# Performance work log

Hardware: AMD Instinct MI355X
Metric: run time of the kernel (lower is better)

## Reference

```python
import math
import jax
import jax.numpy as jnp
from jax import lax

D_MODEL = 2048
BATCH = 1
SEQ = 8192
DEPTH = 4

GRID_W = 64
CTX_LEN = 256
D_MIX = D_MODEL
LRU_W = D_MIX // 2
LRU_HEADS = 4
LRU_HEAD_DIM = LRU_W // LRU_HEADS
LRU_CONV = 4
LRU_C = 8.0
HY_W = D_MIX - LRU_W
HY_CONV = 3
HY_EMB = 33
HY_BANDS = (HY_EMB - 1) // 2
HY_ORDER_DIM = 64
HY_TARGET = 1e-2
HY_FAST_DECAY_PCT = 0.3
HY_SLOW_DECAY_PCT = 1.5
HY_MAX_DECAY = math.log(HY_TARGET) / HY_FAST_DECAY_PCT
HY_MIN_DECAY = math.log(HY_TARGET) / HY_SLOW_DECAY_PCT
IN_COLS = 2 * LRU_W + 3 * HY_W
D_FF = 5632
N_MOD = 9
EPS = 1e-6


def rms_norm(x, g):
    xf = x.astype(jnp.float32)
    y = xf * lax.rsqrt(jnp.mean(xf * xf, axis=-1, keepdims=True) + EPS)
    return (y * g.astype(jnp.float32)).astype(x.dtype)


def modulate(x, g, shift, scale):
    return rms_norm(x, g) * (1 + scale) + shift


def swiglu(u, wg, wu, wd):
    return (jax.nn.silu(u @ wg) * (u @ wu)) @ wd


def ffn_sublayer(h, mod, g, wg, wu, wd):
    shift, scale, gate = mod
    return h + 0.5 * gate * swiglu(modulate(h, g, shift, scale), wg, wu, wd)


def dw_conv(u, w, b):
    K = w.shape[0]
    L = u.shape[1]
    left = (K - 1) // 2
    up = jnp.pad(u, ((0, 0), (left, K - 1 - left), (0, 0)))
    out = b
    for k in range(K):
        out = out + up[:, k:k + L] * w[k]
    return out


def to_col_major(u):
    B, N, C = u.shape
    rows = N // GRID_W
    return u.reshape(B, rows, GRID_W, C).transpose(0, 2, 1, 3).reshape(B, N, C)


def from_col_major(u):
    B, N, C = u.shape
    rows = N // GRID_W
    return u.reshape(B, GRID_W, rows, C).transpose(0, 2, 1, 3).reshape(B, N, C)


def _lin_combine(left, right):
    a1, b1 = left
    a2, b2 = right
    return a1 * a2, a2 * b1 + b2


def rglru_coeffs(xc, wa, ba, wx, bx, lam):
    B, L, _ = xc.shape
    xf = xc.astype(jnp.float32)
    xh = xf.reshape(B, L, LRU_HEADS, LRU_HEAD_DIM)
    r = jax.nn.sigmoid(jnp.einsum('blhd,hde->blhe', xh, wa.astype(jnp.float32)).reshape(B, L, LRU_W) + ba)
    i = jax.nn.sigmoid(jnp.einsum('blhd,hde->blhe', xh, wx.astype(jnp.float32)).reshape(B, L, LRU_W) + bx)
    log_a = -LRU_C * r * jax.nn.softplus(-lam.astype(jnp.float32))
    a = jnp.exp(log_a)
    b = jnp.sqrt(-jnp.expm1(2.0 * log_a)) * (i * xf)
    return a, b


def linear_scan(a, b, h0, reverse):
    A, Bc = lax.associative_scan(_lin_combine, (a, b), axis=1, reverse=reverse)
    if h0 is None:
        return Bc
    return A * h0[:, None, :] + Bc


def bidir_rglru(cv_ctx, cv_lat, wa, ba, wx, bx, lam, need_ctx):
    h_lat = []
    h_ctx = []
    for d in range(2):
        rev = d == 1
        a_c, b_c = rglru_coeffs(cv_ctx, wa[d], ba[d], wx[d], bx[d], lam[d])
        hc = linear_scan(a_c, b_c, None, rev)
        h0 = hc[:, 0] if rev else hc[:, -1]
        a_l, b_l = rglru_coeffs(cv_lat, wa[d], ba[d], wx[d], bx[d], lam[d])
        h_lat.append(linear_scan(a_l, b_l, h0, rev))
        h_ctx.append(hc)
    lat = h_lat[0] + h_lat[1]
    ctx = (h_ctx[0] + h_ctx[1]) if need_ctx else None
    return lat, ctx


def hyena_filters(L, w1, b1, w2, b2, w3, b3, w4, b4, freq):
    f32 = jnp.float32
    t = jnp.linspace(0.0, 1.0, L, dtype=f32)[:, None]
    w = 2.0 * math.pi * jnp.arange(L, dtype=f32) / L
    f = jnp.linspace(1e-4, HY_BANDS - 1, HY_BANDS, dtype=f32)
    ang = w[:, None] * f[None, :]
    z = jnp.concatenate([t, jnp.cos(ang), -jnp.sin(ang)], axis=-1)
    fr = freq.astype(f32)
    h = jnp.sin(fr * (z @ w1.astype(f32) + b1.astype(f32)))
    h = jnp.sin(fr * (h @ w2.astype(f32) + b2.astype(f32)))
    h = jnp.sin(fr * (h @ w3.astype(f32) + b3.astype(f32)))
    k = h @ w4.astype(f32) + b4.astype(f32)
    deltas = jnp.abs(jnp.linspace(HY_MIN_DECAY, HY_MAX_DECAY, HY_W, dtype=f32))
    decay = jnp.exp(-t * deltas[None, :])
    k_fwd = k[:, :HY_W] * decay
    k_bwd = k[:, HY_W:] * decay
    k_full = jnp.concatenate([k_fwd, jnp.zeros((1, HY_W), f32), k_bwd[:0:-1]], axis=0)
    return k_full / jnp.sum(jnp.abs(k_full), axis=0, keepdims=True)


def long_conv(v, k_full, bias):
    L = v.shape[1]
    vf = v.astype(jnp.float32)
    V = jnp.fft.rfft(vf, n=2 * L, axis=1)
    K = jnp.fft.rfft(k_full, n=2 * L, axis=0)
    y = jnp.fft.irfft(V * K[None], n=2 * L, axis=1)[:, :L]
    return (y + vf * bias.astype(jnp.float32)).astype(v.dtype)


def hyena(proj, conv_w, conv_b, k_full, bias):
    z = dw_conv(proj, conv_w, conv_b)
    x0, x1, v = jnp.split(z, 3, axis=-1)
    return long_conv(v * x1, k_full, bias) * x0


def merge_groups(h_lru, yr, y_hy, out_g, w_out):
    lru = h_lru.astype(yr.dtype) * jax.nn.gelu(yr)
    lru = rms_norm(lru, out_g[:LRU_W])
    hy = rms_norm(y_hy, out_g[LRU_W:])
    return jnp.concatenate([lru, hy], axis=-1) @ w_out


def setup_inputs(seed: int = 0) -> dict:
    key = jax.random.key(seed)
    keys = jax.random.split(key, 33)
    f32 = jnp.float32

    def nrm(i, shape, scale):
        return jax.random.normal(keys[i], shape, f32) * scale

    lam_u = jax.random.uniform(keys[19], (DEPTH, 2, LRU_W), f32, 0.9, 0.999)
    lam_s = lam_u ** (1.0 / LRU_C)
    lam = jnp.log(lam_s) - jnp.log1p(-lam_s)
    return {
        'x': nrm(0, (BATCH, SEQ, D_MODEL), 1.0),
        'c': nrm(1, (BATCH, D_MODEL), 1.0),
        'ctx': nrm(2, (BATCH, CTX_LEN, D_MODEL), 1.0),
        'c_ctx': nrm(3, (D_MODEL,), 1.0),
        'ada_w': nrm(4, (DEPTH, D_MODEL, N_MOD * D_MODEL), 0.5 * D_MODEL ** -0.5),
        'ada_b': nrm(5, (DEPTH, N_MOD * D_MODEL), 0.02),
        'norm_g': 1.0 + nrm(6, (DEPTH, 3, D_MODEL), 0.02),
        'ffn_wg': nrm(7, (DEPTH, 2, D_MODEL, D_FF), D_MODEL ** -0.5),
        'ffn_wu': nrm(8, (DEPTH, 2, D_MODEL, D_FF), D_MODEL ** -0.5),
        'ffn_wd': nrm(9, (DEPTH, 2, D_FF, D_MODEL), D_FF ** -0.5),
        'w_in': nrm(10, (DEPTH, D_MODEL, IN_COLS), D_MODEL ** -0.5),
        'w_out': nrm(11, (DEPTH, D_MIX, D_MODEL), D_MIX ** -0.5),
        'out_g': 1.0 + nrm(12, (DEPTH, D_MIX), 0.02),
        'lru_conv_w': nrm(13, (DEPTH, LRU_CONV, LRU_W), LRU_CONV ** -0.5),
        'lru_conv_b': nrm(14, (DEPTH, LRU_W), 0.02),
        'lru_wa': nrm(15, (DEPTH, 2, LRU_HEADS, LRU_HEAD_DIM, LRU_HEAD_DIM), LRU_HEAD_DIM ** -0.5),
        'lru_ba': nrm(16, (DEPTH, 2, LRU_W), 0.02),
        'lru_wx': nrm(17, (DEPTH, 2, LRU_HEADS, LRU_HEAD_DIM, LRU_HEAD_DIM), LRU_HEAD_DIM ** -0.5),
        'lru_bx': nrm(18, (DEPTH, 2, LRU_W), 0.02),
        'lru_lam': lam,
        'hy_conv_w': nrm(20, (DEPTH, HY_CONV, 3 * HY_W), HY_CONV ** -0.5),
        'hy_conv_b': nrm(21, (DEPTH, 3 * HY_W), 0.02),
        'hy_bias': nrm(22, (DEPTH, HY_W), 1.0),
        'filt_w1': nrm(23, (DEPTH, HY_EMB, HY_ORDER_DIM), HY_EMB ** -0.5),
        'filt_b1': nrm(24, (DEPTH, HY_ORDER_DIM), 0.1),
        'filt_w2': nrm(25, (DEPTH, HY_ORDER_DIM, HY_ORDER_DIM), HY_ORDER_DIM ** -0.5),
        'filt_b2': nrm(26, (DEPTH, HY_ORDER_DIM), 0.1),
        'filt_w3': nrm(27, (DEPTH, HY_ORDER_DIM, HY_ORDER_DIM), HY_ORDER_DIM ** -0.5),
        'filt_b3': nrm(28, (DEPTH, HY_ORDER_DIM), 0.1),
        'filt_w4': nrm(29, (DEPTH, HY_ORDER_DIM, 2 * HY_W), HY_ORDER_DIM ** -0.5),
        'filt_b4': nrm(30, (DEPTH, 2 * HY_W), 0.1),
        'filt_freq': 1.0 + nrm(31, (DEPTH, HY_ORDER_DIM), 0.02),
        'final_g': 1.0 + nrm(32, (D_MODEL,), 0.02),
    }


def reference(x, c, ctx, c_ctx, ada_w, ada_b, norm_g, ffn_wg, ffn_wu, ffn_wd, w_in, w_out, out_g,
              lru_conv_w, lru_conv_b, lru_wa, lru_ba, lru_wx, lru_bx, lru_lam,
              hy_conv_w, hy_conv_b, hy_bias, filt_w1, filt_b1, filt_w2, filt_b2, filt_w3, filt_b3,
              filt_w4, filt_b4, filt_freq, final_g):
    n_lat = x.shape[1]
    n_ctx = ctx.shape[1]
    silu_lat = jax.nn.silu(c)[:, None, :]
    silu_ctx = jax.nn.silu(c_ctx)[None, None, :]
    xl = x
    xc = ctx
    for l in range(DEPTH):
        last = l == DEPTH - 1
        col_major = l % 2 == 1
        mod_l = jnp.split(silu_lat @ ada_w[l] + ada_b[l], N_MOD, axis=-1)
        mod_c = jnp.split(silu_ctx @ ada_w[l] + ada_b[l], N_MOD, axis=-1)
        filt = (filt_w1[l], filt_b1[l], filt_w2[l], filt_b2[l], filt_w3[l], filt_b3[l],
                filt_w4[l], filt_b4[l], filt_freq[l])

        xl = ffn_sublayer(xl, mod_l[0:3], norm_g[l, 0], ffn_wg[l, 0], ffn_wu[l, 0], ffn_wd[l, 0])
        xc = ffn_sublayer(xc, mod_c[0:3], norm_g[l, 0], ffn_wg[l, 0], ffn_wu[l, 0], ffn_wd[l, 0])

        ul = modulate(xl, norm_g[l, 1], mod_l[3], mod_l[4])
        uc = modulate(xc, norm_g[l, 1], mod_c[3], mod_c[4])
        if col_major:
            ul = to_col_major(ul)
        pl = ul @ w_in[l]
        pc = uc @ (w_in[l][:, :LRU_W] if last else w_in[l])

        cv_l = dw_conv(pl[..., :LRU_W], lru_conv_w[l], lru_conv_b[l])
        cv_c = dw_conv(pc[..., :LRU_W], lru_conv_w[l], lru_conv_b[l])
        h_lat, h_ctx = bidir_rglru(cv_c, cv_l, lru_wa[l], lru_ba[l], lru_wx[l], lru_bx[l], lru_lam[l], not last)

        k_lat = hyena_filters(n_lat, *filt)
        y_hy_l = hyena(pl[..., 2 * LRU_W:], hy_conv_w[l], hy_conv_b[l], k_lat, hy_bias[l])
        y_lat = merge_groups(h_lat, pl[..., LRU_W:2 * LRU_W], y_hy_l, out_g[l], w_out[l])
        if col_major:
            y_lat = from_col_major(y_lat)
        xl = xl + mod_l[5] * y_lat

        xl = ffn_sublayer(xl, mod_l[6:9], norm_g[l, 2], ffn_wg[l, 1], ffn_wu[l, 1], ffn_wd[l, 1])

        if not last:
            k_ctx = hyena_filters(n_ctx, *filt)
            y_hy_c = hyena(pc[..., 2 * LRU_W:], hy_conv_w[l], hy_conv_b[l], k_ctx, hy_bias[l])
            y_ctx = merge_groups(h_ctx, pc[..., LRU_W:2 * LRU_W], y_hy_c, out_g[l], w_out[l])
            xc = xc + mod_c[5] * y_ctx
            xc = ffn_sublayer(xc, mod_c[6:9], norm_g[l, 2], ffn_wg[l, 1], ffn_wu[l, 1], ffn_wd[l, 1])

    return rms_norm(xl, final_g)
```

## Files before the change

### kernel.hip

```cpp
#include <hip/hip_runtime.h>
#include <cstdio>
#include <cstdint>

#ifndef MK_ONE_LAUNCH
#define MK_ONE_LAUNCH 1
#endif

#define GAS __attribute__((address_space(1)))
#define LAS __attribute__((address_space(3)))
typedef unsigned short bf16;
typedef unsigned v4u __attribute__((ext_vector_type(4)));
typedef unsigned v2u __attribute__((ext_vector_type(2)));
typedef float f32x4 __attribute__((ext_vector_type(4)));
typedef float f32x2 __attribute__((ext_vector_type(2)));
typedef short bf16x8 __attribute__((ext_vector_type(8)));
typedef _Float16 xh;
typedef _Float16 h4 __attribute__((ext_vector_type(4)));
typedef _Float16 h8 __attribute__((ext_vector_type(8)));

constexpr int D = 2048, SEQ = 8192, CTX = 256, MROWS = SEQ + CTX, DEPTH = 4, DFF = 5632;
constexpr int LRU_W = 1024, HY_W = 1024, IN_COLS = 5120, NMODC = 9 * D;
constexpr int GRID_W = 64, GRID_R = SEQ / GRID_W;
constexpr int FFTN = 16384, SPEC_PITCH = 8200;
constexpr float EPS = 1e-6f;
// ... 490 lines not shown
__device__ __forceinline__ float bf_hi(float x) { return __builtin_bit_cast(float, f2bf(x) << 16); }
__device__ __forceinline__ void pro_w4p(const Args& a, int gtid, int nthr) {
    for (int e = gtid; e < DEPTH * 64 * 4 * 64; e += nthr) {
        const int lane = e & 63, s_ = (e >> 6) & 3, cb = (e >> 8) & 63, l = e >> 14, i = lane & 31, h = lane >> 5;
        const float* w4 = a.in[I_FW4] + (size_t)l * 64 * 2048 + 32 * cb + i;
        unsigned hi[4], lo[4];
#pragma unroll
        for (int jj = 0; jj < 4; ++jj) { float v[2], vh[2], vl[2];
#pragma unroll
            for (int q = 0; q < 2; ++q) { const int j = 2 * jj + q, f = 32 * (s_ >> 1) + 16 * (s_ & 1) + 8 * (j >> 2) + 4 * h + (j & 3); v[q] = w4[(size_t)f * 2048]; vh[q] = bf_hi(v[q]); vl[q] = v[q] - vh[q]; }
            hi[jj] = f2bf(vh[0]) | (f2bf(vh[1]) << 16); lo[jj] = f2bf(vl[0]) | (f2bf(vl[1]) << 16); }
        v4u* dst = (v4u*)(a.ws + WS_W4P) + ((size_t)((l * 64 + cb) * 4 + s_) * 2) * 64 + lane;
        dst[0] = (v4u){hi[0], hi[1], hi[2], hi[3]}; dst[64] = (v4u){lo[0], lo[1], lo[2], lo[3]};
    }
}
__device__ __forceinline__ void pro_mods_wave(const Args& a, const LAS float* sl, const LAS float* sc, int widx, int nw, int lane) {
    const int cq = lane & 7, kp = lane >> 3;
    for (int it = widx; it < DEPTH * (NMODC / 32); it += nw) {
        const int l = it / (NMODC / 32), c0 = (it % (NMODC / 32)) * 32 + 4 * cq;
        const float* wp = a.in[I_ADAW] + ((size_t)l * D + kp) * NMODC + c0;
        f32x4 al = {0.f, 0.f, 0.f, 0.f}, ac = {0.f, 0.f, 0.f, 0.f};
#pragma unroll 16
        for (int kk = 0; kk < D / 8; ++kk) { const f32x4 w = *(const f32x4*)(wp + (size_t)kk * 8 * NMODC); const float s1 = sl[kp + 8 * kk], s2 = sc[kp + 8 * kk]; al += w * s1; ac += w * s2; }
#pragma unroll
        for (int j = 0; j < 4; ++j) {
#pragma unroll
            for (int o = 8; o < 64; o <<= 1) { al[j] += __shfl_xor(al[j], o); ac[j] += __shfl_xor(ac[j], o); } }
        if (lane < 8) { const f32x4 bb = *(const f32x4*)(a.in[I_ADAB] + (size_t)l * NMODC + c0);
            *(f32x4*)((float*)(a.ws + WS_MODS) + ((size_t)l * 2 + 0) * NMODC + c0) = al + bb; *(f32x4*)((float*)(a.ws + WS_MODS) + ((size_t)l * 2 + 1) * NMODC + c0) = ac + bb; }
    }
}
__device__ __forceinline__ void pro_filters(const Args& a, int bid, int nb, int wave, int lane, bool do_norm) {
    const int i = lane & 31, h = lane >> 5;
    for (int it = wave * nb + bid; it < DEPTH * 264; it += 8 * nb) {
        const int l = it / 264, q = it % 264, Lsel = q >= 256 ? 1 : 0, tile = Lsel ? q - 256 : q;
        const int L = Lsel ? CTX : SEQ, t = tile * 32 + i;
        const float tt = (float)t / (float)(L - 1), wv = 6.283185307179586f * (float)t / (float)L;
        const float* w1 = a.in[I_FW1] + l * 33 * 64; const float* b1 = a.in[I_FB1] + l * 64;
        const float* w2 = a.in[I_FW2] + l * 64 * 64; const float* b2 = a.in[I_FB2] + l * 64;
        const float* w3 = a.in[I_FW3] + l * 64 * 64; const float* b3 = a.in[I_FB3] + l * 64;
        const float* b4 = a.in[I_FB4] + l * 2048; const float* fr = a.in[I_FREQ] + l * 64;
        f32x16 c0, c1, d0, d1;
#pragma unroll
        for (int r = 0; r < 16; ++r) { c0[r] = b1[accrow(r, h)]; c1[r] = b1[32 + accrow(r, h)]; }
        float w1a[17], w1b[17];
        { int i1 = i; asm volatile("" : "+v"(i1));
#pragma unroll
          for (int s_ = 0; s_ < 17; ++s_) { const int k = 2 * s_ + h; w1a[s_] = k < 33 ? w1[k * 64 + i1] : 0.f; w1b[s_] = k < 33 ? w1[k * 64 + 32 + i1] : 0.f; } }
        __builtin_amdgcn_sched_barrier(0);
#pragma unroll
        for (int s_ = 0; s_ < 17; ++s_) {
            const int k = 2 * s_ + h; float z;
            if (s_ == 0) { z = h ? __cosf(wv * 1e-4f) : tt; }
            else { const int b = (k - 1) & 15; const float f = 1e-4f + (float)b * ((15.0f - 1e-4f) / 15.0f); z = (k <= 16) ? __cosf(wv * f) : -__sinf(wv * f); if (k > 32) z = 0.f; }
            c0 = __builtin_amdgcn_mfma_f32_32x32x2f32(w1a[s_], z, c0, 0, 0, 0); c1 = __builtin_amdgcn_mfma_f32_32x32x2f32(w1b[s_], z, c1, 0, 0, 0);
        }
#pragma unroll
        for (int r = 0; r < 16; ++r) { const int j = accrow(r, h); c0[r] = __sinf(fr[j] * c0[r]); c1[r] = __sinf(fr[32 + j] * c1[r]); }
#pragma unroll 1
        for (int layer = 0; layer < 2; ++layer) {
            const float* w = layer ? w3 : w2; const float* b = layer ? b3 : b2;
            int ii = i; asm volatile("" : "+v"(ii));
#pragma unroll
            for (int r = 0; r < 16; ++r) { d0[r] = b[accrow(r, h)]; d1[r] = b[32 + accrow(r, h)]; }
#pragma unroll
            for (int q4 = 0; q4 < 4; ++q4) {
                float wa[8], wb[8];
#pragma unroll
                for (int r = 0; r < 8; ++r) { const int kk = 32 * (q4 >> 1) + accrow(8 * (q4 & 1) + r, h); wa[r] = w[kk * 64 + ii]; wb[r] = w[kk * 64 + 32 + ii]; }
                __builtin_amdgcn_sched_barrier(0);
#pragma unroll
                for (int r = 0; r < 8; ++r) { const float cv = (q4 >> 1) ? c1[8 * (q4 & 1) + r] : c0[8 * (q4 & 1) + r]; d0 = __builtin_amdgcn_mfma_f32_32x32x2f32(wa[r], cv, d0, 0, 0, 0); d1 = __builtin_amdgcn_mfma_f32_32x32x2f32(wb[r], cv, d1, 0, 0, 0); }
                __builtin_amdgcn_sched_barrier(0);
            }
#pragma unroll
            for (int r = 0; r < 16; ++r) { const int j = accrow(r, h); c0[r] = __sinf(fr[j] * d0[r]); c1[r] = __sinf(fr[32 + j] * d1[r]); }
        }
        bf16x8 Bh[4], Bl[4];
#pragma unroll
        for (int s_ = 0; s_ < 4; ++s_) {
            unsigned wh[4], wl[4];
#pragma unroll
            for (int jj = 0; jj < 4; ++jj) { float v[2], vh[2];
#pragma unroll
                for (int q2 = 0; q2 < 2; ++q2) { const int r = 8 * (s_ & 1) + 2 * jj + q2; v[q2] = (s_ >> 1) ? c1[r] : c0[r]; vh[q2] = bf_hi(v[q2]); }
                wh[jj] = f2bf(vh[0]) | (f2bf(vh[1]) << 16); wl[jj] = f2bf(v[0] - vh[0]) | (f2bf(v[1] - vh[1]) << 16); }
            Bh[s_] = __builtin_bit_cast(bf16x8, (v4u){wh[0], wh[1], wh[2], wh[3]}); Bl[s_] = __builtin_bit_cast(bf16x8, (v4u){wl[0], wl[1], wl[2], wl[3]});
        }
        float* kT = Lsel ? (float*)(a.ws + WS_KTC) + (size_t)l * 2048 * CTX : (float*)(a.ws + WS_KT8) + (size_t)l * 2048 * SEQ;
        float* nrm = (float*)(a.ws + WS_NORM) + (size_t)(l * 2 + Lsel) * 2048;
        const v4u* w4p = (const v4u*)(a.ws + WS_W4P) + (size_t)l * 64 * 4 * 2 * 64 + lane;
        v4u nA[8]; float nbias[16];
        { const int cb = (it * 5) & 63;
#pragma unroll
          for (int q = 0; q < 8; ++q) nA[q] = w4p[(size_t)(cb * 8 + q) * 64];
#pragma unroll
          for (int r = 0; r < 16; ++r) nbias[r] = b4[32 * cb + accrow(r, h)]; }
#pragma unroll 1
        for (int cb_ = 0; cb_ < 64; ++cb_) {
            const int cb = (cb_ + it * 5) & 63;
            bf16x8 Ah[4], Al[4];
#pragma unroll
            for (int s_ = 0; s_ < 4; ++s_) { Ah[s_] = __builtin_bit_cast(bf16x8, nA[2 * s_]); Al[s_] = __builtin_bit_cast(bf16x8, nA[2 * s_ + 1]); }
            f32x16 acc;
#pragma unroll
            for (int r = 0; r < 16; ++r) acc[r] = nbias[r];
            { const int cbn = (cb_ + 1 + it * 5) & 63;
#pragma unroll
              for (int q = 0; q < 8; ++q) nA[q] = w4p[(size_t)(cbn * 8 + q) * 64];
#pragma unroll
              for (int r = 0; r < 16; ++r) nbias[r] = b4[32 * cbn + accrow(r, h)]; }
            __builtin_amdgcn_sched_barrier(0);
#pragma unroll
            for (int s_ = 0; s_ < 4; ++s_) {
                acc = __builtin_amdgcn_mfma_f32_32x32x16_bf16(Al[s_], Bh[s_], acc, 0, 0, 0);
                acc = __builtin_amdgcn_mfma_f32_32x32x16_bf16(Ah[s_], Bl[s_], acc, 0, 0, 0);
                acc = __builtin_amdgcn_mfma_f32_32x32x16_bf16(Ah[s_], Bh[s_], acc, 0, 0, 0);
            }
            const bool bwd = cb >= 32;
            float sv[16];
#pragma unroll
            for (int r = 0; r < 16; ++r) {
                const int col = 32 * cb + accrow(r, h), ch = col & 1023;
                const float delta = fabsf(-3.0701134573253944f + (float)ch * ((-15.350567286626972f + 3.0701134573253944f) / 1023.0f));
                const float kv = acc[r] * __expf(-tt * delta);
                kT[(size_t)col * L + t] = kv;
                sv[r] = (bwd && t == 0) ? 0.f : fabsf(kv);
            }
#pragma unroll
            for (int k = 0; k < 8; ++k) { const bool bit = (i >> 4) & 1; const float keep = bit ? sv[k + 8] : sv[k], send = bit ? sv[k] : sv[k + 8]; sv[k] = keep + __shfl_xor(send, 16); }
#pragma unroll
            for (int k = 0; k < 4; ++k) { const bool bit = (i >> 3) & 1; const float keep = bit ? sv[k + 4] : sv[k], send = bit ? sv[k] : sv[k + 4]; sv[k] = keep + __shfl_xor(send, 8); }
#pragma unroll
            for (int k = 0; k < 2; ++k) { const bool bit = (i >> 2) & 1; const float keep = bit ? sv[k + 2] : sv[k], send = bit ? sv[k] : sv[k + 2]; sv[k] = keep + __shfl_xor(send, 4); }
            { const bool bit = (i >> 1) & 1; const float keep = bit ? sv[1] : sv[0], send = bit ? sv[0] : sv[1]; sv[0] = keep + __shfl_xor(send, 2); }
            sv[0] += __shfl_xor(sv[0], 1);
            if (do_norm && (i & 1) == 0) unsafeAtomicAdd(nrm + 32 * cb + accrow((i >> 1) & 15, h), sv[0]);
        }
    }
}
// ... 74 lines not shown
        p[0] = (f32x4){v0.x, v0.y, v1.x, v1.y}; p[1] = (f32x4){v2.x, v2.y, v3.x, v3.y}; }
    __syncthreads();
}
__device__ __forceinline__ void fft_inv_head(LAS f32x2* x, const LAS f32x2* twh, const LAS f32x2* twl, int tid) {
#pragma unroll 2
    for (int g = tid; g < 4096; g += 512) { LAS f32x4* p = (LAS f32x4*)(x + FA(4 * g)); const f32x4 u0 = p[0], u1 = p[1];
        f32x2 v0 = {u0.x, u0.y}, v1 = {u0.z, u0.w}, v2 = {u1.x, u1.y}, v3 = {u1.z, u1.w};
        const f32x2 a0 = v0 + v1, a1 = v0 - v1, a2 = v2 + v3, d = v2 - v3, a3 = (f32x2){-d.y, d.x};
        v0 = a0 + a2; v2 = a0 - a2; v1 = a1 + a3; v3 = a1 - a3;
        p[0] = (f32x4){v0.x, v0.y, v1.x, v1.y}; p[1] = (f32x4){v2.x, v2.y, v3.x, v3.y}; }
    __syncthreads();
#pragma unroll
    for (int g = tid; g < 1024; g += 512) { const int hi = g >> 2, lo = g & 3, base = hi * 64 + lo; f32x2 v[16];
#pragma unroll
        for (int j = 0; j < 16; ++j) v[j] = x[FA(base + 4 * j)];
        r16_inv(v, twid(twh, twl, lo * 256));
#pragma unroll
        for (int j = 0; j < 16; ++j) x[FA(base + 4 * j)] = v[j]; }
    __syncthreads();
#pragma unroll
    for (int g = tid; g < 1024; g += 512) { const int hi = g >> 6, lo = g & 63, base = hi * 1024 + lo; f32x2 v[16];
#pragma unroll
        for (int j = 0; j < 16; ++j) v[j] = x[FA(base + 64 * j)];
        r16_inv(v, twid(twh, twl, lo * 16));
#pragma unroll
        for (int j = 0; j < 16; ++j) x[FA(base + 64 * j)] = v[j]; }
    __syncthreads();
}

__device__ __forceinline__ void pro_fftk(const Args& a, LAS unsigned char* lds, int bid, int nb, int tid) {
    LAS f32x2* x = (LAS f32x2*)lds; LAS f32x2* twh = (LAS f32x2*)(lds + FFT_TW_OFF); LAS f32x2* twl = twh + 64;
    fft_tables(twh, twl, tid);
    __syncthreads();
    for (int it = bid; it < DEPTH * 512; it += nb) {
        const int l = it >> 9, p = it & 511, c1 = 2 * p, c2 = c1 + 1;
        const float* kT = (const float*)(a.ws + WS_KT8) + (size_t)l * 2048 * SEQ;
        const float* nrm = (const float*)(a.ws + WS_NORM) + (size_t)(l * 2) * 2048;
        const float i1 = 1.0f / (nrm[c1] + nrm[1024 + c1]), i2 = 1.0f / (nrm[c2] + nrm[1024 + c2]);
#pragma unroll
        for (int b = tid; b < 1024; b += 512) { f32x2 v[16];
#pragma unroll
            for (int j = 0; j < 8; ++j) v[j] = (f32x2){kT[(size_t)c1 * SEQ + b + 1024 * j] * i1, kT[(size_t)c2 * SEQ + b + 1024 * j] * i2};
#pragma unroll
            for (int j = 8; j < 16; ++j) { const int idx = b + 1024 * j;
                v[j] = idx == SEQ ? (f32x2){0.f, 0.f} : (f32x2){kT[(size_t)(1024 + c1) * SEQ + (FFTN - idx)] * i1, kT[(size_t)(1024 + c2) * SEQ + (FFTN - idx)] * i2}; }
            r16_fwd(v, twid(twh, twl, b));
            fft_store_p1(x, v, b); }
        fft_fwd_tail(x, twh, twl, tid);
        v2u* spec = (v2u*)(a.ws + WS_SPEC) + ((size_t)l * 512 + p) * SPEC_PITCH;
        const float sc = 0.5f;
        for (int pe = tid; pe <= FFTN / 2; pe += 512) {
            const int pp = pe < FFTN / 2 ? 2 * pe : 1, f = brev14(pp), qq = brev14((FFTN - f) & (FFTN - 1));
            const f32x2 zf = x[FA(pp)], zn = x[FA(qq)];
            const f32x2 k1 = (f32x2){0.5f * (zf.x + zn.x), 0.5f * (zf.y - zn.y)};
            const f32x2 dd = (f32x2){zf.x - zn.x, zf.y + zn.y};
            const f32x2 k2 = (f32x2){0.5f * dd.y, -0.5f * dd.x};
            spec[pe] = (v2u){pack_h2((k1.x + k2.x) * sc, (k1.y + k2.y) * sc), pack_h2((k1.x - k2.x) * sc, (k1.y - k2.y) * sc)};
        }
        __syncthreads();
    }
}

__device__ __forceinline__ void ph_norm(const Args& a, int l, int s, int nslab, int gw, int ngw, int lane) {
    xh* X = (xh*)(a.ws + WS_X); bf16* U = (bf16*)(a.ws + WS_U);
    const bool in_l = (l == 0 && s == 0), in_c = (l == 0 && s <= 1);
    const float* g = a.in[I_NORMG] + ((size_t)l * 3 + s) * D;
    const bool permute = (s == 1) && (l & 1);
    const int nbk = ngw >> 3, bidk = gw >> 3, wv = gw & 7;
    const bool ctxw = wv == 0;
    if (!ctxw && !in_l) {
        const float* mod = (const float*)(a.ws + WS_MODS) + (size_t)l * 2 * NMODC + (size_t)(3 * s) * D;
        f32x4 ga[4][2], sh[4][2];
#pragma unroll
        for (int j = 0; j < 4; ++j)
#pragma unroll
            for (int h = 0; h < 2; ++h) { const int c = 8 * lane + 512 * j + 4 * h; ga[j][h] = *(const f32x4*)(g + c) * (*(const f32x4*)(mod + D + c) + 1.0f); sh[j][h] = *(const f32x4*)(mod + c); }
        const int step = nbk * 7; int r = bidk * 7 + (wv - 1);
        h8 cur[4];
        if (r < SEQ) { const int src = permute ? (r & (GRID_R - 1)) * GRID_W + (r >> 7) : r; const h8* xr = (const h8*)(X + (size_t)src * D) + lane;
#pragma unroll
            for (int j = 0; j < 4; ++j) cur[j] = xr[64 * j]; }
        while (r < SEQ) {
            const int rn = r + step, rq = rn < SEQ ? rn : r; h8 nxt[4];
            { const int src = permute ? (rq & (GRID_R - 1)) * GRID_W + (rq >> 7) : rq; const h8* xr = (const h8*)(X + (size_t)src * D) + lane;
#pragma unroll
              for (int j = 0; j < 4; ++j) nxt[j] = xr[64 * j]; }
// ... 183 lines not shown
#pragma unroll
            for (int q = 0; q < 4; ++q) { const float wv = w4[q];
#pragma unroll
                for (int j = 0; j < 4; ++j) acc[j] = fmaf(kk[lane + 64 * j - (s4 + q) + 255], wv, acc[j]); } }
        const float hb = a.in[I_HBIAS][l * 1024 + c];
#pragma unroll
        for (int j = 0; j < 4; ++j) ((float*)(a.ws + WS_YCTX))[(size_t)c * CTX + lane + 64 * j] = acc[j] + hb * wr[j];
        LDS_WAIT(); asm volatile("" ::: "memory");
    }
}

__device__ __forceinline__ void ph_fftconv(const Args& a, int l, LAS unsigned char* lds, int bid, int nb, int tid) {
    LAS f32x2* x = (LAS f32x2*)lds; LAS f32x2* twh = (LAS f32x2*)(lds + FFT_TW_OFF); LAS f32x2* twl = twh + 64;
    fft_tables(twh, twl, tid);
    __syncthreads();
    for (int p = bid; p < 512; p += nb) {
        const bf16* w1 = (const bf16*)(a.ws + WS_WT) + (size_t)(2 * p) * SEQ; const bf16* w2 = w1 + SEQ;
        const v2u* spec = (const v2u*)(a.ws + WS_SPEC) + ((size_t)l * 512 + p) * SPEC_PITCH;
        v2u sp[16];
#pragma unroll
        for (int k = 0; k < 16; ++k) sp[k] = spec[tid + 512 * k];
        { unsigned u1[8], u2[8];
#pragma unroll
          for (int j = 0; j < 8; ++j) { u1[j] = *(const unsigned*)(w1 + 2 * tid + 1024 * j); u2[j] = *(const unsigned*)(w2 + 2 * tid + 1024 * j); }
#pragma unroll
          for (int e = 0; e < 2; ++e) { const int b = 2 * tid + e; f32x2 v[16];
#pragma unroll
            for (int j = 0; j < 8; ++j) v[j] = e ? (f32x2){bf_hi2(u1[j]), bf_hi2(u2[j])} : (f32x2){bf_lo(u1[j]), bf_lo(u2[j])};
#pragma unroll
            for (int j = 8; j < 16; ++j) v[j] = (f32x2){0.f, 0.f};
            r16_fwd(v, twid(twh, twl, b));
            fft_store_p1(x, v, b); } }
        fft_fwd_tail(x, twh, twl, tid);
#pragma unroll
        for (int k = 0; k <= 16; ++k) {
            const int pe = tid + 512 * k; if (k == 16 && tid != 0) break;
            const int pp = k < 16 ? 2 * pe : 1, f = brev14(pp), qq = brev14((FFTN - f) & (FFTN - 1));
            const v2u ab = k < 16 ? sp[k < 16 ? k : 0] : spec[FFTN / 2]; const f32x2 A = {h_lo(ab.x), h_hi(ab.x)}, B = {h_lo(ab.y), h_hi(ab.y)};
            const f32x2 zf = x[FA(pp)], zn = x[FA(qq)];
            const f32x2 yp = cmul(A, zf) + cmulc(B, zn);
            if (qq != pp) { const f32x2 cz = (f32x2){zf.x, -zf.y};
                const f32x2 yq = cmulc(zn, A) + (f32x2){B.x * cz.x + B.y * cz.y, B.x * cz.y - B.y * cz.x}; x[FA(qq)] = yq; }
            x[FA(pp)] = yp;
        }
        __syncthreads();
        fft_inv_head(x, twh, twl, tid);
        const float hb1 = a.in[I_HBIAS][l * 1024 + 2 * p], hb2 = a.in[I_HBIAS][l * 1024 + 2 * p + 1];
        bf16* y1 = (bf16*)(a.ws + WS_YT) + (size_t)(2 * p) * SEQ; bf16* y2 = y1 + SEQ;
        { unsigned u1[8], u2[8]; f32x2 yo[2][8];
#pragma unroll
          for (int j = 0; j < 8; ++j) { u1[j] = *(const unsigned*)(w1 + 2 * tid + 1024 * j); u2[j] = *(const unsigned*)(w2 + 2 * tid + 1024 * j); }
#pragma unroll
          for (int e = 0; e < 2; ++e) { const int b = 2 * tid + e; f32x2 v[16];
#pragma unroll
            for (int j = 0; j < 16; ++j) v[j] = x[FA(b + 1024 * j)];
            r16_inv(v, twid(twh, twl, b));
#pragma unroll
            for (int j = 0; j < 8; ++j) yo[e][j] = (f32x2){v[j].x * (1.0f / FFTN) + hb1 * (e ? bf_hi2(u1[j]) : bf_lo(u1[j])), v[j].y * (1.0f / FFTN) + hb2 * (e ? bf_hi2(u2[j]) : bf_lo(u2[j]))}; }
#pragma unroll
          for (int j = 0; j < 8; ++j) { *(unsigned*)(y1 + 2 * tid + 1024 * j) = pk2(yo[0][j].x, yo[1][j].x); *(unsigned*)(y2 + 2 * tid + 1024 * j) = pk2(yo[0][j].y, yo[1][j].y); } }
        __syncthreads();
    }
}

__device__ __forceinline__ void ph_merge(const Args& a, int l, LAS unsigned char* lds, int jlo, int jhi, int jstep, int tid, int part) {
    LAS float* T = (LAS float*)lds;
    const int lane = tid & 63, wave = tid >> 6;
    const bf16* P = (const bf16*)(a.ws + WS_P); bf16* U = (bf16*)(a.ws + WS_U);
    const float* og = a.in[I_OUTG] + (size_t)l * D;
    for (int j = jlo; j < jhi; j += jstep) {
        const bool isctx = j >= SEQ / 32; const int jc = j - SEQ / 32;
        const int r0 = isctx ? SEQ + 32 * jc : 32 * j, qf = isctx ? jc : 8 + j, qb = isctx ? 7 - jc : 8 + (SEQ / 32 - 1) - j;
        v4u yv[16];
        if (part == 0) {
#pragma unroll
            for (int idx = 0; idx < 16; ++idx) yv[idx] = (v4u){0u, 0u, 0u, 0u}; }
        else if (isctx) { const float* YT = (const float*)(a.ws + WS_YCTX) + (r0 - SEQ);
#pragma unroll
            for (int idx = 0; idx < 16; ++idx) { const int v_ = idx * 8 + wave, seg = v_ & 7, c = (v_ >> 3) * 64 + lane; yv[idx] = *(const v4u*)(YT + (size_t)c * CTX + 4 * seg); } }
        else { const bf16* YT = (const bf16*)(a.ws + WS_YT) + r0;
#pragma unroll
            for (int idx = 0; idx < 16; ++idx) { const int v_ = idx * 8 + wave, seg = v_ & 7, c = (v_ >> 3) * 64 + lane; const v2u q = *(const v2u*)(YT + (size_t)c * SEQ + 4 * seg);
                yv[idx] = (v4u){q.x, q.y, 0u, 0u}; } }
        if (part != 1) { const int ch = 2 * tid;
          float sf0, sf1, sb0, sb1;
          if (isctx) { sf0 = sf1 = sb0 = sb1 = 0.f;
              for (int q = 0; q < qf; ++q) { const f32x2 sa = *(const f32x2*)((const float*)(a.ws + WS_SUMA) + (size_t)q * 1024 + ch), sb = *(const f32x2*)((const float*)(a.ws + WS_SUMB) + (size_t)q * 1024 + ch); sf0 = sa.x * sf0 + sb.x; sf1 = sa.y * sf1 + sb.y; }
              for (int q = 0; q < qb; ++q) { const f32x2 sa = *(const f32x2*)((const float*)(a.ws + WS_SUMA) + ((size_t)NCHUNK + q) * 1024 + ch), sb = *(const f32x2*)((const float*)(a.ws + WS_SUMB) + ((size_t)NCHUNK + q) * 1024 + ch); sb0 = sa.x * sb0 + sb.x; sb1 = sa.y * sb1 + sb.y; } }
          else { const f32x2 cf = *(const f32x2*)((const float*)(a.ws + WS_CARRY) + (size_t)qf * 1024 + ch), cb = *(const f32x2*)((const float*)(a.ws + WS_CARRY) + ((size_t)NCHUNK + qb) * 1024 + ch); sf0 = cf.x; sf1 = cf.y; sb0 = cb.x; sb1 = cb.y; }
          const unsigned* ABf = (const unsigned*)(a.ws + WS_ABP) + (size_t)r0 * 1024 + ch; const unsigned* ABb = ABf + (size_t)MROWS * 1024;
#pragma unroll 1
          for (int hf_ = 0; hf_ < 2; ++hf_) { v2u w[16];
#pragma unroll
              for (int i = 0; i < 16; ++i) w[i] = *(const v2u*)(ABf + (size_t)(16 * hf_ + i) * 1024);
#pragma unroll
              for (int i = 0; i < 16; ++i) { sf0 = lru_step(h_lo(w[i].x), h_hi(w[i].x), sf0); sf1 = lru_step(h_lo(w[i].y), h_hi(w[i].y), sf1); *(LAS f32x2*)(T + (16 * hf_ + i) * 1024 + ch) = (f32x2){sf0, sf1}; } }
#pragma unroll 1
          for (int hf_ = 1; hf_ >= 0; --hf_) { v2u w[16]; unsigned yrw[16];
#pragma unroll
              for (int i = 0; i < 16; ++i) { w[i] = *(const v2u*)(ABb + (size_t)(16 * hf_ + i) * 1024); yrw[i] = *(const unsigned*)(P + (size_t)(r0 + 16 * hf_ + i) * IN_COLS + 1024 + ch); }
#pragma unroll
              for (int i = 15; i >= 0; --i) { sb0 = lru_step(h_lo(w[i].x), h_hi(w[i].x), sb0); sb1 = lru_step(h_lo(w[i].y), h_hi(w[i].y), sb1);
                  LAS f32x2* tp = (LAS f32x2*)(T + (16 * hf_ + i) * 1024 + ch); const f32x2 hf = *tp;
                  *tp = (f32x2){(hf.x + sb0) * gelu_tanh_f(bf_lo(yrw[i])), (hf.y + sb1) * gelu_tanh_f(bf_hi2(yrw[i]))}; } }
        }
        __syncthreads();
        if (part != 1) { f32x4 ogv[4];
#pragma unroll
          for (int k = 0; k < 4; ++k) ogv[k] = *(const f32x4*)(og + 4 * lane + 256 * k);
#pragma unroll
          for (int rr = 0; rr < 4; ++rr) { const int i = wave * 4 + rr; f32x4 v[4]; float ss = 0.f;
#pragma unroll
            for (int k = 0; k < 4; ++k) { v[k] = *(const LAS f32x4*)(T + i * 1024 + 4 * lane + 256 * k); ss += (v[k].x * v[k].x + v[k].y * v[k].y) + (v[k].z * v[k].z + v[k].w * v[k].w); }
            const float rs = rsqrtf(wave_sum(ss) * (1.0f / 1024.0f) + EPS);
#pragma unroll
            for (int k = 0; k < 4; ++k) { const int c = 4 * lane + 256 * k; const f32x4 y = v[k] * rs * ogv[k]; v2u w; w.x = pk2(y.x, y.y); w.y = pk2(y.z, y.w);
                *(v2u*)(U + (size_t)(r0 + i) * D + c) = w; } } }
        __syncthreads();
        if (part != 0) {
#pragma unroll
            for (int idx = 0; idx < 16; ++idx) { const int v_ = idx * 8 + wave, seg = v_ & 7, c = (v_ >> 3) * 64 + lane;
                const v4u q = yv[idx];
                const f32x4 y = isctx ? __builtin_bit_cast(f32x4, q) : (f32x4){bf_lo(q.x), bf_hi2(q.x), bf_lo(q.y), bf_hi2(q.y)};
                T[(4 * seg + 0) * 1024 + c] = y.x; T[(4 * seg + 1) * 1024 + c] = y.y; T[(4 * seg + 2) * 1024 + c] = y.z; T[(4 * seg + 3) * 1024 + c] = y.w; }
        }
        __syncthreads();
        if (part != 0) { f32x4 ogv[4]; v2u xw[4][4];
#pragma unroll
          for (int k = 0; k < 4; ++k) ogv[k] = *(const f32x4*)(og + 1024 + 4 * lane + 256 * k);
#pragma unroll
          for (int rr = 0; rr < 4; ++rr)
#pragma unroll
            for (int k = 0; k < 4; ++k) xw[rr][k] = *(const v2u*)((const bf16*)(a.ws + WS_X0) + (size_t)(r0 + wave * 4 + rr) * 1024 + 4 * lane + 256 * k);
#pragma unroll
          for (int rr = 0; rr < 4; ++rr) { const int i = wave * 4 + rr; f32x4 v[4]; float ss = 0.f;
#pragma unroll
            for (int k = 0; k < 4; ++k) { const v2u q = xw[rr][k]; v[k] = *(const LAS f32x4*)(T + i * 1024 + 4 * lane + 256 * k) * (f32x4){bf_lo(q.x), bf_hi2(q.x), bf_lo(q.y), bf_hi2(q.y)}; ss += (v[k].x * v[k].x + v[k].y * v[k].y) + (v[k].z * v[k].z + v[k].w * v[k].w); }
            const float rs = rsqrtf(wave_sum(ss) * (1.0f / 1024.0f) + EPS);
#pragma unroll
            for (int k = 0; k < 4; ++k) { const int c = 4 * lane + 256 * k; const f32x4 y = v[k] * rs * ogv[k]; v2u w; w.x = pk2(y.x, y.y); w.y = pk2(y.z, y.w);
                *(v2u*)(U + (size_t)(r0 + i) * D + 1024 + c) = w; } } }
        __syncthreads();
    }
}

__device__ __forceinline__ void ph_final(const Args& a, int gw, int ngw, int lane) {
    const xh* X = (const xh*)(a.ws + WS_X); const float* g = a.in[I_FINALG];
    for (int r = gw; r < SEQ; r += ngw) {
        const h4* xr = (const h4*)(X + (size_t)r * D) + lane; h4 t[8]; f32x4 v[8]; float ss = 0.f;
#pragma unroll
        for (int j = 0; j < 8; ++j) t[j] = xr[64 * j];
#pragma unroll
        for (int j = 0; j < 8; ++j) { v[j] = __builtin_convertvector(t[j], f32x4); ss += (v[j].x * v[j].x + v[j].y * v[j].y) + (v[j].z * v[j].z + v[j].w * v[j].w); }
        const float rs = rsqrtf(wave_sum(ss) * (1.0f / D) + EPS);
        f32x4* o = (f32x4*)(a.out + (size_t)r * D) + lane;
#pragma unroll
        for (int j = 0; j < 8; ++j) o[64 * j] = v[j] * rs * *(const f32x4*)(g + 4 * lane + 256 * j);
    }
}

__global__ void __launch_bounds__(512, 2) fwd_kernel(Args a) {
    extern __shared__ __attribute__((aligned(16))) unsigned char lds_raw[];
    LAS unsigned char* lds = (LAS unsigned char*)lds_raw;
    const int lo = a.ph_lo, hi = a.ph_hi;
#if MK_ONE_LAUNCH
    if (threadIdx.x < 16) ((LAS unsigned*)(lds + LDS_CTLW))[threadIdx.x] = 0u;
    __syncthreads();
    XcdBarrier bar = xcd_barrier_post((unsigned*)(a.ws + WS_CTL) + 4096, (volatile LAS unsigned*)(lds + LDS_CTLW));
#define GRID_BAR() xcd_barrier(bar)
#else
#define GRID_BAR() do { } while (0)
#endif
#ifndef DBG_ONLY
#define DBG_ONLY (-1)
#endif
#define EN(tag) (DBG_ONLY < 0 || DBG_ONLY == (tag))
#ifndef DBG_REP
#define DBG_REP 0
#endif
#define REP(tag) for (int rep_ = 0; rep_ < (((DBG_REP >> (tag)) & 1) ? 2 : 1); ++rep_)
#define IN(k) (lo <= (k) && (k) < hi)
#define FRESH() int tid = threadIdx.x; asm volatile("" : "+v"(tid)); const int lane = tid & 63, wave = __builtin_amdgcn_readfirstlane(tid >> 6); int bid = blockIdx.x; asm volatile("" : "+s"(bid)); const int nb = gridDim.x, gw = bid * 8 + wave, ngw = nb * 8; (void)lane; (void)gw; (void)ngw; (void)nb
#define SEAM(k) do { if (IN((k) + 1)) GRID_BAR(); } while (0)

    if (IN(PH_PRO0)) {
        FRESH();
        REP(0) if (EN(0)) pro_weights(a, lds, gw, ngw, wave, lane);
        for (int i = bid * 512 + tid; i < DEPTH * 2 * 1024; i += nb * 512) ((float*)(a.ws + WS_SP8))[i] = 8.0f * log1pf(expf(-a.in[I_LAM][i]));
        __syncthreads();
        pro_w4p(a, bid * 512 + tid, nb * 512);
// ... 116 lines not shown
```

Baseline: 6.692 ms.

## Prefetch global loads ahead of use across filter, FFT, norm and final phases

Several independent latency-hiding tweaks. The filter-kernel FFT now loads the next item's raw filter values and norms into registers while the current FFT runs. The spectrum post-processing loops read LDS values into register arrays before computing. Gain and x0 loads in the merge phase are hoisted ahead of barriers, and the final RMSNorm software-pipelines row loads using 16-byte half vectors with gain held in registers. The pro_filters work-item mapping and the rotation offset of its column-block order also change. This raises register pressure, which could reduce occupancy.

```diff
diff --git a/kernel.hip b/kernel.hip
--- a/kernel.hip
+++ b/kernel.hip
@@ -546,7 +546,7 @@
 }
 __device__ __forceinline__ void pro_filters(const Args& a, int bid, int nb, int wave, int lane, bool do_norm) {
     const int i = lane & 31, h = lane >> 5;
-    for (int it = wave * nb + bid; it < DEPTH * 264; it += 8 * nb) {
+    for (int it = wave < 4 ? bid * 4 + wave : 4 * nb + (wave - 4) * nb + bid; it < DEPTH * 264; it += 8 * nb) {
         const int l = it / 264, q = it % 264, Lsel = q >= 256 ? 1 : 0, tile = Lsel ? q - 256 : q;
         const int L = Lsel ? CTX : SEQ, t = tile * 32 + i;
         const float tt = (float)t / (float)(L - 1), wv = 6.283185307179586f * (float)t / (float)L;
@@ -605,21 +605,21 @@
         float* nrm = (float*)(a.ws + WS_NORM) + (size_t)(l * 2 + Lsel) * 2048;
         const v4u* w4p = (const v4u*)(a.ws + WS_W4P) + (size_t)l * 64 * 4 * 2 * 64 + lane;
         v4u nA[8]; float nbias[16];
-        { const int cb = (it * 5) & 63;
+        { const int cb = (bid * 5) & 63;
 #pragma unroll
           for (int q = 0; q < 8; ++q) nA[q] = w4p[(size_t)(cb * 8 + q) * 64];
 #pragma unroll
           for (int r = 0; r < 16; ++r) nbias[r] = b4[32 * cb + accrow(r, h)]; }
 #pragma unroll 1
         for (int cb_ = 0; cb_ < 64; ++cb_) {
-            const int cb = (cb_ + it * 5) & 63;
+            const int cb = (cb_ + bid * 5) & 63;
             bf16x8 Ah[4], Al[4];
 #pragma unroll
             for (int s_ = 0; s_ < 4; ++s_) { Ah[s_] = __builtin_bit_cast(bf16x8, nA[2 * s_]); Al[s_] = __builtin_bit_cast(bf16x8, nA[2 * s_ + 1]); }
             f32x16 acc;
 #pragma unroll
             for (int r = 0; r < 16; ++r) acc[r] = nbias[r];
-            { const int cbn = (cb_ + 1 + it * 5) & 63;
+            { const int cbn = (cb_ + 1 + bid * 5) & 63;
 #pragma unroll
               for (int q = 0; q < 8; ++q) nA[q] = w4p[(size_t)(cbn * 8 + q) * 64];
 #pragma unroll
@@ -760,26 +760,36 @@
     LAS f32x2* x = (LAS f32x2*)lds; LAS f32x2* twh = (LAS f32x2*)(lds + FFT_TW_OFF); LAS f32x2* twl = twh + 64;
     fft_tables(twh, twl, tid);
     __syncthreads();
+    float raw[2][16][2]; float nr[4];
+#define FK_LOAD(item) do { const int l_ = (item) >> 9, p_ = (item) & 511; const float* kT_ = (const float*)(a.ws + WS_KT8) + (size_t)l_ * 2048 * SEQ; \
+        const float* nrm_ = (const float*)(a.ws + WS_NORM) + (size_t)(l_ * 2) * 2048; \
+        nr[0] = nrm_[2 * p_]; nr[1] = nrm_[1024 + 2 * p_]; nr[2] = nrm_[2 * p_ + 1]; nr[3] = nrm_[1024 + 2 * p_ + 1]; \
+        _Pragma("unroll") for (int e = 0; e < 2; ++e) { const int b_ = tid + 512 * e; \
+            _Pragma("unroll") for (int j = 0; j < 8; ++j) { raw[e][j][0] = kT_[(size_t)(2 * p_) * SEQ + b_ + 1024 * j]; raw[e][j][1] = kT_[(size_t)(2 * p_ + 1) * SEQ + b_ + 1024 * j]; } \
+            _Pragma("unroll") for (int j = 8; j < 16; ++j) { int s_ = FFTN - (b_ + 1024 * j); s_ = s_ > SEQ - 1 ? SEQ - 1 : s_;            \
+                raw[e][j][0] = kT_[(size_t)(1024 + 2 * p_) * SEQ + s_]; raw[e][j][1] = kT_[(size_t)(1024 + 2 * p_ + 1) * SEQ + s_]; } } } while (0)
+    if (bid < DEPTH * 512) FK_LOAD(bid);
     for (int it = bid; it < DEPTH * 512; it += nb) {
-        const int l = it >> 9, p = it & 511, c1 = 2 * p, c2 = c1 + 1;
-        const float* kT = (const float*)(a.ws + WS_KT8) + (size_t)l * 2048 * SEQ;
-        const float* nrm = (const float*)(a.ws + WS_NORM) + (size_t)(l * 2) * 2048;
-        const float i1 = 1.0f / (nrm[c1] + nrm[1024 + c1]), i2 = 1.0f / (nrm[c2] + nrm[1024 + c2]);
-#pragma unroll
-        for (int b = tid; b < 1024; b += 512) { f32x2 v[16];
-#pragma unroll
-            for (int j = 0; j < 8; ++j) v[j] = (f32x2){kT[(size_t)c1 * SEQ + b + 1024 * j] * i1, kT[(size_t)c2 * SEQ + b + 1024 * j] * i2};
-#pragma unroll
-            for (int j = 8; j < 16; ++j) { const int idx = b + 1024 * j;
-                v[j] = idx == SEQ ? (f32x2){0.f, 0.f} : (f32x2){kT[(size_t)(1024 + c1) * SEQ + (FFTN - idx)] * i1, kT[(size_t)(1024 + c2) * SEQ + (FFTN - idx)] * i2}; }
+        const int l = it >> 9, p = it & 511;
+        const float i1 = 1.0f / (nr[0] + nr[1]), i2 = 1.0f / (nr[2] + nr[3]);
+#pragma unroll
+        for (int e = 0; e < 2; ++e) { const int b = tid + 512 * e; f32x2 v[16];
+#pragma unroll
+            for (int j = 0; j < 16; ++j) v[j] = (j >= 8 && b + 1024 * j == SEQ) ? (f32x2){0.f, 0.f} : (f32x2){raw[e][j][0] * i1, raw[e][j][1] * i2};
             r16_fwd(v, twid(twh, twl, b));
             fft_store_p1(x, v, b); }
+        if (it + nb < DEPTH * 512) FK_LOAD(it + nb);
         fft_fwd_tail(x, twh, twl, tid);
         v2u* spec = (v2u*)(a.ws + WS_SPEC) + ((size_t)l * 512 + p) * SPEC_PITCH;
         const float sc = 0.5f;
-        for (int pe = tid; pe <= FFTN / 2; pe += 512) {
-            const int pp = pe < FFTN / 2 ? 2 * pe : 1, f = brev14(pp), qq = brev14((FFTN - f) & (FFTN - 1));
-            const f32x2 zf = x[FA(pp)], zn = x[FA(qq)];
+        f32x2 zfv[16], znv[16];
+#pragma unroll
+        for (int k = 0; k < 16; ++k) { const int pp = 2 * (tid + 512 * k), f = brev14(pp), qq = brev14((FFTN - f) & (FFTN - 1)); zfv[k] = x[FA(pp)]; znv[k] = x[FA(qq)]; }
+#pragma unroll
+        for (int k = 0; k <= 16; ++k) {
+            const int pe = tid + 512 * k; if (k == 16 && tid != 0) break;
+            const int pp = k < 16 ? 2 * pe : 1, f = brev14(pp), qq = brev14((FFTN - f) & (FFTN - 1));
+            const f32x2 zf = k < 16 ? zfv[k < 16 ? k : 0] : x[FA(pp)], zn = k < 16 ? znv[k < 16 ? k : 0] : x[FA(qq)];
             const f32x2 k1 = (f32x2){0.5f * (zf.x + zn.x), 0.5f * (zf.y - zn.y)};
             const f32x2 dd = (f32x2){zf.x - zn.x, zf.y + zn.y};
             const f32x2 k2 = (f32x2){0.5f * dd.y, -0.5f * dd.x};
@@ -1029,12 +1039,15 @@
             r16_fwd(v, twid(twh, twl, b));
             fft_store_p1(x, v, b); } }
         fft_fwd_tail(x, twh, twl, tid);
+        f32x2 zfv[16], znv[16];
+#pragma unroll
+        for (int k = 0; k < 16; ++k) { const int pp = 2 * (tid + 512 * k), f = brev14(pp), qq = brev14((FFTN - f) & (FFTN - 1)); zfv[k] = x[FA(pp)]; znv[k] = x[FA(qq)]; }
 #pragma unroll
         for (int k = 0; k <= 16; ++k) {
             const int pe = tid + 512 * k; if (k == 16 && tid != 0) break;
             const int pp = k < 16 ? 2 * pe : 1, f = brev14(pp), qq = brev14((FFTN - f) & (FFTN - 1));
             const v2u ab = k < 16 ? sp[k < 16 ? k : 0] : spec[FFTN / 2]; const f32x2 A = {h_lo(ab.x), h_hi(ab.x)}, B = {h_lo(ab.y), h_hi(ab.y)};
-            const f32x2 zf = x[FA(pp)], zn = x[FA(qq)];
+            const f32x2 zf = k < 16 ? zfv[k < 16 ? k : 0] : x[FA(pp)], zn = k < 16 ? znv[k < 16 ? k : 0] : x[FA(qq)];
             const f32x2 yp = cmul(A, zf) + cmulc(B, zn);
             if (qq != pp) { const f32x2 cz = (f32x2){zf.x, -zf.y};
                 const f32x2 yq = cmulc(zn, A) + (f32x2){B.x * cz.x + B.y * cz.y, B.x * cz.y - B.y * cz.x}; x[FA(qq)] = yq; }
@@ -1079,6 +1092,7 @@
 #pragma unroll
             for (int idx = 0; idx < 16; ++idx) { const int v_ = idx * 8 + wave, seg = v_ & 7, c = (v_ >> 3) * 64 + lane; const v2u q = *(const v2u*)(YT + (size_t)c * SEQ + 4 * seg);
                 yv[idx] = (v4u){q.x, q.y, 0u, 0u}; } }
+        f32x4 ogl[4];
         if (part != 1) { const int ch = 2 * tid;
           float sf0, sf1, sb0, sb1;
           if (isctx) { sf0 = sf1 = sb0 = sb1 = 0.f;
@@ -1086,6 +1100,8 @@
               for (int q = 0; q < qb; ++q) { const f32x2 sa = *(const f32x2*)((const float*)(a.ws + WS_SUMA) + ((size_t)NCHUNK + q) * 1024 + ch), sb = *(const f32x2*)((const float*)(a.ws + WS_SUMB) + ((size_t)NCHUNK + q) * 1024 + ch); sb0 = sa.x * sb0 + sb.x; sb1 = sa.y * sb1 + sb.y; } }
           else { const f32x2 cf = *(const f32x2*)((const float*)(a.ws + WS_CARRY) + (size_t)qf * 1024 + ch), cb = *(const f32x2*)((const float*)(a.ws + WS_CARRY) + ((size_t)NCHUNK + qb) * 1024 + ch); sf0 = cf.x; sf1 = cf.y; sb0 = cb.x; sb1 = cb.y; }
           const unsigned* ABf = (const unsigned*)(a.ws + WS_ABP) + (size_t)r0 * 1024 + ch; const unsigned* ABb = ABf + (size_t)MROWS * 1024;
+#pragma unroll
+          for (int k = 0; k < 4; ++k) ogl[k] = *(const f32x4*)(og + 4 * lane + 256 * k);
 #pragma unroll 1
           for (int hf_ = 0; hf_ < 2; ++hf_) { v2u w[16];
 #pragma unroll
@@ -1104,7 +1120,7 @@
         __syncthreads();
         if (part != 1) { f32x4 ogv[4];
 #pragma unroll
-          for (int k = 0; k < 4; ++k) ogv[k] = *(const f32x4*)(og + 4 * lane + 256 * k);
+          for (int k = 0; k < 4; ++k) ogv[k] = ogl[k];
 #pragma unroll
           for (int rr = 0; rr < 4; ++rr) { const int i = wave * 4 + rr; f32x4 v[4]; float ss = 0.f;
 #pragma unroll
@@ -1114,6 +1130,15 @@
             for (int k = 0; k < 4; ++k) { const int c = 4 * lane + 256 * k; const f32x4 y = v[k] * rs * ogv[k]; v2u w; w.x = pk2(y.x, y.y); w.y = pk2(y.z, y.w);
                 *(v2u*)(U + (size_t)(r0 + i) * D + c) = w; } } }
         __syncthreads();
+        f32x4 ogv2[4]; v2u xw[4][4];
+        if (part != 0) {
+#pragma unroll
+          for (int k = 0; k < 4; ++k) ogv2[k] = *(const f32x4*)(og + 1024 + 4 * lane + 256 * k);
+#pragma unroll
+          for (int rr = 0; rr < 4; ++rr)
+#pragma unroll
+            for (int k = 0; k < 4; ++k) xw[rr][k] = *(const v2u*)((const bf16*)(a.ws + WS_X0) + (size_t)(r0 + wave * 4 + rr) * 1024 + 4 * lane + 256 * k);
+        }
         if (part != 0) {
 #pragma unroll
             for (int idx = 0; idx < 16; ++idx) { const int v_ = idx * 8 + wave, seg = v_ & 7, c = (v_ >> 3) * 64 + lane;
@@ -1122,13 +1147,9 @@
                 T[(4 * seg + 0) * 1024 + c] = y.x; T[(4 * seg + 1) * 1024 + c] = y.y; T[(4 * seg + 2) * 1024 + c] = y.z; T[(4 * seg + 3) * 1024 + c] = y.w; }
         }
         __syncthreads();
-        if (part != 0) { f32x4 ogv[4]; v2u xw[4][4];
-#pragma unroll
-          for (int k = 0; k < 4; ++k) ogv[k] = *(const f32x4*)(og + 1024 + 4 * lane + 256 * k);
-#pragma unroll
-          for (int rr = 0; rr < 4; ++rr)
-#pragma unroll
-            for (int k = 0; k < 4; ++k) xw[rr][k] = *(const v2u*)((const bf16*)(a.ws + WS_X0) + (size_t)(r0 + wave * 4 + rr) * 1024 + 4 * lane + 256 * k);
+        if (part != 0) { f32x4 ogv[4];
+#pragma unroll
+          for (int k = 0; k < 4; ++k) ogv[k] = ogv2[k];
 #pragma unroll
           for (int rr = 0; rr < 4; ++rr) { const int i = wave * 4 + rr; f32x4 v[4]; float ss = 0.f;
 #pragma unroll
@@ -1143,16 +1164,32 @@
 
 __device__ __forceinline__ void ph_final(const Args& a, int gw, int ngw, int lane) {
     const xh* X = (const xh*)(a.ws + WS_X); const float* g = a.in[I_FINALG];
-    for (int r = gw; r < SEQ; r += ngw) {
-        const h4* xr = (const h4*)(X + (size_t)r * D) + lane; h4 t[8]; f32x4 v[8]; float ss = 0.f;
-#pragma unroll
-        for (int j = 0; j < 8; ++j) t[j] = xr[64 * j];
-#pragma unroll
-        for (int j = 0; j < 8; ++j) { v[j] = __builtin_convertvector(t[j], f32x4); ss += (v[j].x * v[j].x + v[j].y * v[j].y) + (v[j].z * v[j].z + v[j].w * v[j].w); }
+    f32x4 gg[4][2];
+#pragma unroll
+    for (int j = 0; j < 4; ++j)
+#pragma unroll
+        for (int h = 0; h < 2; ++h) gg[j][h] = *(const f32x4*)(g + 8 * lane + 512 * j + 4 * h);
+    int r = gw; h8 cur[4];
+    if (r < SEQ) { const h8* xr = (const h8*)(X + (size_t)r * D) + lane;
+#pragma unroll
+        for (int j = 0; j < 4; ++j) cur[j] = xr[64 * j]; }
+    while (r < SEQ) {
+        const int rn = r + ngw, rq = rn < SEQ ? rn : r; h8 nxt[4];
+        { const h8* xr = (const h8*)(X + (size_t)rq * D) + lane;
+#pragma unroll
+          for (int j = 0; j < 4; ++j) nxt[j] = xr[64 * j]; }
+        f32x4 v[4][2]; float ss = 0.f;
+#pragma unroll
+        for (int j = 0; j < 4; ++j) { v[j][0] = __builtin_convertvector(__builtin_shufflevector(cur[j], cur[j], 0, 1, 2, 3), f32x4); v[j][1] = __builtin_convertvector(__builtin_shufflevector(cur[j], cur[j], 4, 5, 6, 7), f32x4);
+#pragma unroll
+            for (int h = 0; h < 2; ++h) ss += (v[j][h].x * v[j][h].x + v[j][h].y * v[j][h].y) + (v[j][h].z * v[j][h].z + v[j][h].w * v[j][h].w); }
         const float rs = rsqrtf(wave_sum(ss) * (1.0f / D) + EPS);
-        f32x4* o = (f32x4*)(a.out + (size_t)r * D) + lane;
-#pragma unroll
-        for (int j = 0; j < 8; ++j) o[64 * j] = v[j] * rs * *(const f32x4*)(g + 4 * lane + 256 * j);
+        float* o = a.out + (size_t)r * D + 8 * lane;
+#pragma unroll
+        for (int j = 0; j < 4; ++j) { *(f32x4*)(o + 512 * j) = v[j][0] * rs * gg[j][0]; *(f32x4*)(o + 512 * j + 4) = v[j][1] * rs * gg[j][1]; }
+#pragma unroll
+        for (int j = 0; j < 4; ++j) cur[j] = nxt[j];
+        r = rn;
     }
 }
 
```

Result: no change. 6.628 ms (-1.0%).
